# Kernel tuning notes

Measured on AMD Instinct MI355X. Metric: run time of the kernel, lower is better.

Reference implementation:

```python
"""Hybrid interleaved decoder trunk: differential attention (layer 0) and multi-head latent attention (layer 1), each followed by a dense SwiGLU FFN, with sandwich RMSNorm.

Inputs:
  x          (BATCH, SEQ, D_MODEL) float32 residual stream
  positions  (BATCH, SEQ) int32 absolute token positions (contiguous, random start offset)
  weights    per-layer / per-mixer parameters (see setup_inputs)
Output:
  (BATCH, SEQ, D_MODEL) residual stream after DEPTH layers.
"""
import math
import jax, jax.numpy as jnp
from jax import lax

D_MODEL = 2048
BATCH = 1
SEQ = 16384
DEPTH = 2

N_MIXERS = 2
N_DIFF_LAYERS = (DEPTH + 1) // 2
N_MLA_LAYERS = DEPTH // 2

DIFF_HEAD_DIM = 128
DIFF_V_DIM = 2 * DIFF_HEAD_DIM
DIFF_HEADS = D_MODEL // DIFF_V_DIM
DIFF_QK_WIDTH = 2 * DIFF_HEADS * DIFF_HEAD_DIM
DIFF_QKV_WIDTH = 2 * DIFF_QK_WIDTH + DIFF_HEADS * DIFF_V_DIM

MLA_HEADS = D_MODEL // 128
MLA_Q_LORA = 512
MLA_KV_LORA = 512
MLA_NOPE_DIM = 128
MLA_ROPE_DIM = 64
MLA_V_DIM = 128
MLA_DOWN_WIDTH = MLA_Q_LORA + MLA_KV_LORA + MLA_ROPE_DIM
ROPE_THETA = 10000.0

def _round_up(n, m):
    return ((n + m - 1) // m) * m
FFN_HIDDEN = _round_up(-(-8 * D_MODEL // 3), 256)

Q_BLOCK = 128
EPS = 1e-6


def _rmsnorm(x, g):
    xf = x.astype(jnp.float32)
    y = xf * lax.rsqrt(jnp.mean(xf * xf, axis=-1, keepdims=True) + EPS)
    return (y * g.astype(jnp.float32)).astype(x.dtype)


def _seq_blocks(t):
    b, h, s, d = t.shape
    return t.reshape(b, h, s // Q_BLOCK, Q_BLOCK, d).transpose(2, 0, 1, 3, 4)


def _unblock(o):
    nb, b, h, qb, d = o.shape
    return o.transpose(1, 2, 0, 3, 4).reshape(b, h, nb * qb, d)


def _pos_blocks(positions):
    b, s = positions.shape
    return positions.reshape(b, s // Q_BLOCK, Q_BLOCK).transpose(1, 0, 2)


def _causal_mask(blk, s):
    q_idx = blk * Q_BLOCK + jnp.arange(Q_BLOCK)
    k_idx = jnp.arange(s)
    return k_idx[None, :] <= q_idx[:, None]


def _masked_softmax(scores, causal):
    return jax.nn.softmax(jnp.where(causal, scores, -jnp.inf), axis=-1)


def _alibi_slopes(n_heads):
    return jnp.exp2(-8.0 * jnp.arange(1, n_heads + 1, dtype=jnp.float32) / n_heads)


def _rope_tables(positions, dim):
    inv_freq = ROPE_THETA ** (-jnp.arange(0, dim, 2, dtype=jnp.float32) / dim)
    ang = positions.astype(jnp.float32)[..., None] * inv_freq
    return jnp.cos(ang), jnp.sin(ang)


def _apply_rope(x, cos, sin):
    x1, x2 = jnp.split(x, 2, axis=-1)
    cos = cos.astype(x.dtype)
    sin = sin.astype(x.dtype)
    return jnp.concatenate([x1 * cos - x2 * sin, x2 * cos + x1 * sin], axis=-1)


def _diff_attention(h, w_qkv, lam, subln, w_o, positions, layer_idx):
    """Differential attention with ALiBi. h: (B, S, D) -> (B, S, D)."""
    b, s, _ = h.shape
    H, dk, dv = DIFF_HEADS, DIFF_HEAD_DIM, DIFF_V_DIM
    qkv = h @ w_qkv
    q, k, v = jnp.split(qkv, [DIFF_QK_WIDTH, 2 * DIFF_QK_WIDTH], axis=-1)
    q = q.reshape(b, s, H, 2, dk).transpose(0, 2, 3, 1, 4)
    k = k.reshape(b, s, H, 2, dk).transpose(0, 2, 3, 1, 4)
    v = v.reshape(b, s, H, dv).transpose(0, 2, 1, 3)
    q1, q2 = q[:, :, 0], q[:, :, 1]
    k1, k2 = k[:, :, 0], k[:, :, 1]

    lambda_init = 0.8 - 0.6 * math.exp(-0.3 * layer_idx)
    lf = lam.astype(jnp.float32)
    lam_full = jnp.exp(jnp.sum(lf[0] * lf[1])) - jnp.exp(jnp.sum(lf[2] * lf[3])) + lambda_init
    slopes = _alibi_slopes(H)
    scale = dk ** -0.5
    pos_k = positions.astype(jnp.float32)

    def block(args):
        blk, q1b, q2b, pq = args
        dist = jnp.abs(pq.astype(jnp.float32)[:, :, None] - pos_k[:, None, :])
        bias = -slopes[None, :, None, None] * dist[:, None]
        causal = _causal_mask(blk, s)
        s1 = jnp.einsum('bhqd,bhkd->bhqk', q1b, k1).astype(jnp.float32) * scale + bias
        s2 = jnp.einsum('bhqd,bhkd->bhqk', q2b, k2).astype(jnp.float32) * scale + bias
        p = _masked_softmax(s1, causal) - lam_full * _masked_softmax(s2, causal)
        return jnp.einsum('bhqk,bhkd->bhqd', p.astype(v.dtype), v)

    nb = s // Q_BLOCK
    o = lax.map(block, (jnp.arange(nb), _seq_blocks(q1), _seq_blocks(q2), _pos_blocks(positions)))
    o = _unblock(o)
    o = _rmsnorm(o, subln) * (1.0 - lambda_init)
    o = o.transpose(0, 2, 1, 3).reshape(b, s, H * dv)
    return o @ w_o


def _mla(h, w_down, q_norm, kv_norm, w_uq, w_ukv, w_o, positions):
    """Multi-head latent attention with decoupled rotary key. h: (B, S, D) -> (B, S, D)."""
    b, s, _ = h.shape
    H = MLA_HEADS
    c = h @ w_down
    cq, ckv, k_rope = jnp.split(c, [MLA_Q_LORA, MLA_Q_LORA + MLA_KV_LORA], axis=-1)
    q = (_rmsnorm(cq, q_norm) @ w_uq).reshape(b, s, H, MLA_NOPE_DIM + MLA_ROPE_DIM)
    kv = (_rmsnorm(ckv, kv_norm) @ w_ukv).reshape(b, s, H, MLA_NOPE_DIM + MLA_V_DIM)
    q_nope, q_rope = jnp.split(q, [MLA_NOPE_DIM], axis=-1)
    k_nope, v = jnp.split(kv, [MLA_NOPE_DIM], axis=-1)

    cos, sin = _rope_tables(positions, MLA_ROPE_DIM)
    q_rope = _apply_rope(q_rope, cos[:, :, None], sin[:, :, None])
    k_rope = _apply_rope(k_rope, cos, sin)

    q_nope = q_nope.transpose(0, 2, 1, 3)
    q_rope = q_rope.transpose(0, 2, 1, 3)
    k_nope = k_nope.transpose(0, 2, 1, 3)
    v = v.transpose(0, 2, 1, 3)
    scale = (MLA_NOPE_DIM + MLA_ROPE_DIM) ** -0.5

    def block(args):
        blk, qnb, qrb = args
        causal = _causal_mask(blk, s)
        sc = (jnp.einsum('bhqd,bhkd->bhqk', qnb, k_nope)
              + jnp.einsum('bhqr,bkr->bhqk', qrb, k_rope)).astype(jnp.float32) * scale
        p = _masked_softmax(sc, causal)
        return jnp.einsum('bhqk,bhkd->bhqd', p.astype(v.dtype), v)

    nb = s // Q_BLOCK
    o = lax.map(block, (jnp.arange(nb), _seq_blocks(q_nope), _seq_blocks(q_rope)))
    o = _unblock(o).transpose(0, 2, 1, 3).reshape(b, s, H * MLA_V_DIM)
    return o @ w_o


def _swiglu(h, w_in, w_out):
    g, u = jnp.split(h @ w_in, [FFN_HIDDEN], axis=-1)
    return (jax.nn.silu(g) * u) @ w_out


def setup_inputs(seed: int = 0) -> dict:
    key = jax.random.key(seed)
    ks = jax.random.split(key, 16)
    f32 = jnp.float32

    def dense(k, shape, fan_in):
        return jax.random.normal(k, shape, f32) * fan_in ** -0.5

    def gain(k, shape):
        return 1.0 + 0.02 * jax.random.normal(k, shape, f32)

    x = jax.random.normal(ks[0], (BATCH, SEQ, D_MODEL), f32)
    offset = jax.random.randint(ks[1], (BATCH, 1), 0, 4096, dtype=jnp.int32)
    positions = offset + jnp.arange(SEQ, dtype=jnp.int32)[None, :]
    norm_gains = gain(ks[2], (DEPTH, 4, D_MODEL))

    diff_w_qkv = dense(ks[3], (N_DIFF_LAYERS, D_MODEL, DIFF_QKV_WIDTH), D_MODEL)
    diff_lambda = 0.1 * jax.random.normal(ks[4], (N_DIFF_LAYERS, 4, DIFF_HEAD_DIM), f32)
    diff_subln = gain(ks[5], (N_DIFF_LAYERS, DIFF_V_DIM))
    diff_w_o = dense(ks[6], (N_DIFF_LAYERS, DIFF_HEADS * DIFF_V_DIM, D_MODEL), DIFF_HEADS * DIFF_V_DIM)

    mla_w_down = dense(ks[7], (N_MLA_LAYERS, D_MODEL, MLA_DOWN_WIDTH), D_MODEL)
    mla_q_norm = gain(ks[8], (N_MLA_LAYERS, MLA_Q_LORA))
    mla_kv_norm = gain(ks[9], (N_MLA_LAYERS, MLA_KV_LORA))
    mla_w_uq = dense(ks[10], (N_MLA_LAYERS, MLA_Q_LORA, MLA_HEADS * (MLA_NOPE_DIM + MLA_ROPE_DIM)), MLA_Q_LORA)
    mla_w_ukv = dense(ks[11], (N_MLA_LAYERS, MLA_KV_LORA, MLA_HEADS * (MLA_NOPE_DIM + MLA_V_DIM)), MLA_KV_LORA)
    mla_w_o = dense(ks[12], (N_MLA_LAYERS, MLA_HEADS * MLA_V_DIM, D_MODEL), MLA_HEADS * MLA_V_DIM)

    ffn_w_in = dense(ks[13], (DEPTH, D_MODEL, 2 * FFN_HIDDEN), D_MODEL)
    ffn_w_out = dense(ks[14], (DEPTH, FFN_HIDDEN, D_MODEL), FFN_HIDDEN)

    return {"x": x, "positions": positions, "norm_gains": norm_gains,
            "diff_w_qkv": diff_w_qkv, "diff_lambda": diff_lambda, "diff_subln": diff_subln, "diff_w_o": diff_w_o,
            "mla_w_down": mla_w_down, "mla_q_norm": mla_q_norm, "mla_kv_norm": mla_kv_norm,
            "mla_w_uq": mla_w_uq, "mla_w_ukv": mla_w_ukv, "mla_w_o": mla_w_o,
            "ffn_w_in": ffn_w_in, "ffn_w_out": ffn_w_out}


def reference(x, positions, norm_gains, diff_w_qkv, diff_lambda, diff_subln, diff_w_o,
              mla_w_down, mla_q_norm, mla_kv_norm, mla_w_uq, mla_w_ukv, mla_w_o,
              ffn_w_in, ffn_w_out):
    for i in range(DEPTH):
        g = norm_gains[i]
        hm = _rmsnorm(x, g[0])
        j = i // N_MIXERS
        if i % N_MIXERS == 0:
            y = _diff_attention(hm, diff_w_qkv[j], diff_lambda[j], diff_subln[j], diff_w_o[j], positions, i)
        else:
            y = _mla(hm, mla_w_down[j], mla_q_norm[j], mla_kv_norm[j], mla_w_uq[j], mla_w_ukv[j], mla_w_o[j], positions)
        x = x + _rmsnorm(y, g[1])
        y = _swiglu(_rmsnorm(x, g[2]), ffn_w_in[i], ffn_w_out[i])
        x = x + _rmsnorm(y, g[3])
    return x
```

## Files before the change

### kernel.hip

```cpp
#include <hip/hip_runtime.h>
#include <hip/hip_cooperative_groups.h>
#include <cstdio>
#include <cstdint>
#include <cmath>
#include <cstring>
namespace cg = cooperative_groups;

namespace pg8 {
#define PG8_LAS __attribute__((address_space(3)))
typedef unsigned short bf16_t;
typedef short bf16x8 __attribute__((ext_vector_type(8)));
typedef float f32x4 __attribute__((ext_vector_type(4)));
typedef unsigned u32x4 __attribute__((ext_vector_type(4)));
constexpr int BM = 256, BK = 64, HALF = 128, HTB = HALF * BK * 2  , STAGE_BYTES = 8 * HTB, NXCD = 8, WGM = 8;

__host__ __device__ __forceinline__ int lds_byte(int r, int c) { const int st = (r >> 4) * 2 + (c >> 5), rr = r & 15, cc = c & 31, ob = rr * 64 + cc * 2; return st * 1024 + (ob ^ (((ob >> 9) & 1) << 5)); }
__host__ __device__ __forceinline__ void stage_rc(int b, int& R, int& C) { const int st = b / 1024, sb = b % 1024, swz = sb ^ (((sb >> 9) & 1) << 5); R = (st >> 1) * 16 + swz / 64; C = (st & 1) * 32 + (swz % 64) / 2; }
__host__ __device__ __forceinline__ int perm32(int rho) { const int n = rho >> 4, i = rho & 15; return 8 * (i >> 2) + 4 * n + (i & 3); }

struct Unit { int pm, pn; };
struct Gemm { const bf16_t* A; const bf16_t* Bt; int M, N, K; };

struct StaticOrder {
    int nM, nN, nwg, G, c;
// ... 265 lines not shown

struct Args {
    const bf16_t* Q; int qpitch;
    const bf16_t* K; int kpitch;
    const bf16_t* K2; int k2pitch;
    const bf16_t* V; int vpitch;
    const float* posf;
    float c1, slope2;
    const float* kmaxt; const float* pmaxt; const float* pmint;
};

#define ATT_WAITV(n) asm volatile("s_waitcnt vmcnt(" #n ")" ::: "memory")
template <int MODE>
__device__ __forceinline__ float attn_run(ALAS unsigned char* lds, const Args& A, int q0, f32x16 (&o)[Cfg<MODE>::DV / 32]) {
    constexpr int DQK = Cfg<MODE>::DQK, DV = Cfg<MODE>::DV, NKB = DQK / 64, NDB = DV / 32, NSTEP = DQK / 16;
    constexpr int KBYTES = 64 * DQK * 2, VBYTES = 64 * DV * 2, KOFF = 0, VOFF = 2 * KBYTES, POSOFF = 2 * KBYTES + 3 * VBYTES;
    constexpr int VBATCH = VBYTES / 8192;
    static_assert(POSOFF + 512 <= 131072 + 2048, "attention LDS");
    const int tid = threadIdx.x, lane = tid & 63, r32 = lane & 31, hi = lane >> 5; const int wid = __builtin_amdgcn_readfirstlane(tid >> 6);
    const int grp = wid >> 2;
    const int qrow0 = q0 + 32 * wid, qidx = qrow0 + r32;
    const int NT = (q0 + 256) / 64;
    bf16x8 qr[NSTEP];
    { const bf16_t* qp = A.Q + (size_t)qidx * A.qpitch + 8 * hi;
#pragma unroll
      for (int s = 0; s < NSTEP; ++s) qr[s] = *(const bf16x8*)(qp + 16 * s); }
    const float pqf = (MODE == 0) ? A.posf[qidx] : 0.f;
    const int krow_ = tid >> 3, kch_ = (tid & 7) ^ ((krow_ >> 1) & 7);
    const unsigned kofs = (unsigned)(krow_ * A.kpitch + kch_ * 8) * 2u;
    const unsigned k2ofs = (MODE == 1) ? (unsigned)(krow_ * A.k2pitch + kch_ * 8) * 2u : 0u;
    const unsigned vofs = (unsigned)((((tid >> 5) / NDB) * 8 + ((tid >> 2) & 7)) * A.vpitch + ((tid >> 5) % NDB) * 32 + (tid & 3) * 8) * 2u;
    auto issueK = [&](int t, int) {
        const unsigned dst = (unsigned)__builtin_amdgcn_readfirstlane((int)(unsigned)(uintptr_t)(lds + KOFF + (t & 1) * KBYTES + wid * 1024));
        const char* kb0 = (const char*)(A.K + (size_t)t * 64 * A.kpitch) + kofs;
        glds16(kb0, dst); glds16(kb0 + 128, dst + 8192);
        if (MODE == 1) glds16((const char*)(A.K2 + (size_t)t * 64 * A.k2pitch) + k2ofs, dst + 16384);
        if (MODE == 0) { if (lane < 16) glds16(A.posf + t * 64 + lane * 4, (unsigned)__builtin_amdgcn_readfirstlane((int)(unsigned)(uintptr_t)(lds + POSOFF + (t & 1) * 256))); }
    };
    auto issueV = [&](int t, int) {
        const unsigned dst = (unsigned)__builtin_amdgcn_readfirstlane((int)(unsigned)(uintptr_t)(lds + VOFF + (t % 3) * VBYTES + wid * 1024));
        const char* vb0 = (const char*)(A.V + (size_t)t * 64 * A.vpitch) + vofs;
#pragma unroll
        for (int rd = 0; rd < VBATCH; ++rd) glds16(vb0 + (size_t)rd * (128 / NDB) * A.vpitch * 2, dst + rd * 8192);
    };
    { int tq = tid; asm volatile("" : "+v"(tq)); issueK(0, tq); issueV(0, tq); }
#pragma unroll
    for (int db = 0; db < NDB; ++db)
#pragma unroll
        for (int r = 0; r < 16; ++r) o[db][r] = 0.f;
    float mrun = -1.0e30f, lrun = 0.f;
    const float k2 = (MODE == 0) ? A.slope2 / A.c1 : 0.f;
    bf16x8 pa[4];
#pragma unroll
    for (int i = 0; i < 4; ++i) pa[i] = (bf16x8){0, 0, 0, 0, 0, 0, 0, 0};

    auto qks = [&](int t, int tq) {
        if (64 * t > qrow0 + 31) return;
        const int lq = tq & 63, r32q = lq & 31, hiq = lq >> 5;
        const int koff = r32q * 128, kx = (r32q >> 1) & 7;
        const ALAS unsigned char* kbuf = lds + KOFF + (t & 1) * KBYTES;
        f32x16 s0, s1;
#pragma unroll
        for (int r = 0; r < 16; ++r) { s0[r] = 0.f; s1[r] = 0.f; }
        __builtin_amdgcn_s_setprio(2);
#pragma unroll
        for (int s = 0; s < NSTEP; ++s) {
            const int kb = s >> 2, ch = 2 * (s & 3) + hiq;
            const ALAS unsigned char* p = kbuf + kb * 8192 + koff + ((ch ^ kx) * 16);
            const bf16x8 k0 = *(const ALAS bf16x8*)p, k1 = *(const ALAS bf16x8*)(p + 4096);
            s0 = __builtin_amdgcn_mfma_f32_32x32x16_bf16(k0, qr[s], s0, 0, 0, 0);
            s1 = __builtin_amdgcn_mfma_f32_32x32x16_bf16(k1, qr[s], s1, 0, 0, 0);

        }
        __builtin_amdgcn_s_setprio(0);
        if (MODE == 0) {
            const ALAS float* pk = (const ALAS float*)(lds + POSOFF + (t & 1) * 256);
#pragma unroll
            for (int g = 0; g < 4; ++g) {
                const f32x4 p0 = *(const ALAS f32x4*)(pk + 8 * g + 4 * hiq), p1 = *(const ALAS f32x4*)(pk + 32 + 8 * g + 4 * hiq);
#pragma unroll
                for (int j = 0; j < 4; ++j) {
                    s0[4 * g + j] = __builtin_fmaf(-k2, __builtin_fabsf(pqf - p0[j]), s0[4 * g + j]);
                    s1[4 * g + j] = __builtin_fmaf(-k2, __builtin_fabsf(pqf - p1[j]), s1[4 * g + j]);
                }
            }
        }
        if (64 * t + 63 > qrow0) {
#pragma unroll
            for (int r = 0; r < 16; ++r) { const int kv = 64 * t + crow(r, hi); if (kv > qidx) s0[r] = -INFINITY; if (kv + 32 > qidx) s1[r] = -INFINITY; }
        }
        if (MODE == 1) asm volatile("s_nop 15\n\ts_nop 7" : "+v"(s0), "+v"(s1));
        float mx = rowmax32(s0, s1);
        { auto rr = __builtin_amdgcn_permlane32_swap(__float_as_uint(mx), __float_as_uint(mx), false, false); mx = __builtin_fmaxf(__uint_as_float(rr[0]), __uint_as_float(rr[1])); }
        if (__any(mx > mrun)) {
            const float mnew = __builtin_fmaxf(mrun, mx);
            const float alpha = __builtin_amdgcn_exp2f((mrun - mnew) * A.c1);
            mrun = mnew; lrun *= alpha;
#pragma unroll
            for (int db = 0; db < NDB; ++db)
#pragma unroll
                for (int r = 0; r < 16; ++r) o[db][r] *= alpha;
        }
        const float nm = -mrun * A.c1;
        lrun += exp_sum32(s0, s1, A.c1, nm);
        { u32x4 w;
          w.x = cvtpk(s0[0], s0[1]); w.y = cvtpk(s0[2], s0[3]); w.z = cvtpk(s0[4], s0[5]); w.w = cvtpk(s0[6], s0[7]); pa[0] = __builtin_bit_cast(bf16x8, w);
          w.x = cvtpk(s0[8], s0[9]); w.y = cvtpk(s0[10], s0[11]); w.z = cvtpk(s0[12], s0[13]); w.w = cvtpk(s0[14], s0[15]); pa[1] = __builtin_bit_cast(bf16x8, w);
          w.x = cvtpk(s1[0], s1[1]); w.y = cvtpk(s1[2], s1[3]); w.z = cvtpk(s1[4], s1[5]); w.w = cvtpk(s1[6], s1[7]); pa[2] = __builtin_bit_cast(bf16x8, w);
          w.x = cvtpk(s1[8], s1[9]); w.y = cvtpk(s1[10], s1[11]); w.z = cvtpk(s1[12], s1[13]); w.w = cvtpk(s1[14], s1[15]); pa[3] = __builtin_bit_cast(bf16x8, w); }
    };
    auto pv = [&](int t, int tq) {
        if (64 * t > qrow0 + 31) return;
        const int lq = tq & 63, hiq = lq >> 5;
        const int voff = (4 * hiq + ((lq & 15) >> 2)) * 64 + ((lq >> 4) & 1) * 32 + (lq & 3) * 8;
        const ALAS unsigned char* vbuf = lds + VOFF + (t % 3) * VBYTES;
#pragma unroll
        for (int db = 0; db < NDB; ++db) {
#pragma unroll
            for (int ks = 0; ks < 4; ++ks) {
                const ALAS unsigned char* vp = vbuf + ((2 * ks) * NDB + db) * 512 + voff;
                const s16x4 lo = vtr(vp), hh = vtr(vp + NDB * 512);
                const bf16x8 vf = (bf16x8){lo[0], lo[1], lo[2], lo[3], hh[0], hh[1], hh[2], hh[3]};
                o[db] = __builtin_amdgcn_mfma_f32_32x32x16_bf16(vf, pa[ks], o[db], 0, 0, 0);
            }

        }
    };
    if (grp == 0) {
        for (int t = 0; t <= NT; ++t) {
            ATT_WAITV(0);
            __builtin_amdgcn_s_barrier();
            asm volatile("" ::: "memory");
            int tq = tid; asm volatile("" : "+v"(tq));
            if (t + 1 < NT) { issueK(t + 1, tq); issueV(t + 1, tq); }
            if (t < NT) { qks(t, tq); pv(t, tq); }
        }
    } else {
        for (int t = 0; t <= NT; ++t) {
            ATT_WAITV(0);
            __builtin_amdgcn_s_barrier();
            asm volatile("" ::: "memory");
            int tq = tid; asm volatile("" : "+v"(tq));
            if (t + 1 < NT) { issueK(t + 1, tq); issueV(t + 1, tq); }
            if (t >= 1) pv(t - 1, tq);
            if (t < NT) qks(t, tq);
        }
    }
    asm volatile("s_waitcnt lgkmcnt(0)" ::: "memory");
    __syncthreads();
    const float lt = lrun + __shfl_xor(lrun, 32);
    return 1.0f / lt;
}

constexpr int PR_K = 0, PR_V = 32768, PR_POS = 131072, PR_P = 131072 + 512, PR_AL = PR_P + 16384, PR_FLAG = PR_AL + 1024, PR_X = PR_FLAG + 256, PR_BND = PR_X + 4096, PR_STOP = PR_BND + 3072, PR_END = PR_STOP + 64;
__device__ __forceinline__ float attn_diff_pair(ALAS unsigned char* lds, const Args& A, int q0, f32x16 (&o)[4]) {
    const int tid = threadIdx.x, lane = tid & 63, r32 = lane & 31, hi = lane >> 5; const int wid = __builtin_amdgcn_readfirstlane(tid >> 6);
    const int pw = wid & 3;
    const bool prod = wid < 4;
    const int qrow0 = q0 + 32 * pw, qidx = qrow0 + r32;
    const int NT = (q0 + 128) / 64;
    bf16x8 qr[8];
    float pqs = 0.f, qn = 0.f;
    if (prod) {
        const bf16_t* qp = A.Q + (size_t)qidx * A.qpitch + 8 * hi;
#pragma unroll
        for (int s = 0; s < 8; ++s) qr[s] = *(const bf16x8*)(qp + 16 * s);
        pqs = A.posf[qidx];
        float ssq = 0.f;
#pragma unroll
        for (int s = 0; s < 8; ++s)
#pragma unroll
            for (int j = 0; j < 8; ++j) { const float v = __uint_as_float(((unsigned)(unsigned short)qr[s][j]) << 16); ssq += v * v; }
        ssq += __shfl_xor(ssq, 32);
        qn = sqrtf(ssq) * 1.002f;
    } else {
#pragma unroll
        for (int s = 0; s < 8; ++s) qr[s] = (bf16x8){0, 0, 0, 0, 0, 0, 0, 0};
    }
    const int l0 = tid - 256;
    const unsigned kofs = (unsigned)((l0 >> 3) * A.kpitch + (((l0 & 7) ^ ((l0 >> 4) & 7)) * 8)) * 2u;
    const unsigned vofs = (unsigned)(((l0 >> 2) & 7) * A.vpitch + (l0 >> 5) * 32 + (l0 & 3) * 8) * 2u;
    auto issueKV = [&](int t, int st) {
        const char* kb = (const char*)(A.K + (size_t)t * 64 * A.kpitch) + kofs;
        const char* vbp = (const char*)(A.V + (size_t)t * 64 * A.vpitch) + vofs;
        const unsigned kdst = (unsigned)__builtin_amdgcn_readfirstlane((int)(unsigned)(uintptr_t)(lds + PR_K + (st & 1) * 16384 + (wid - 4) * 1024));
        const unsigned vdst = (unsigned)__builtin_amdgcn_readfirstlane((int)(unsigned)(uintptr_t)(lds + PR_V + (st % 3) * 32768 + (wid - 4) * 1024));
#pragma unroll
        for (int v = 0; v < 2; ++v) { const char* ksrc = kb + (size_t)v * 32 * A.kpitch * 2;
            glds16(ksrc, kdst + v * 4096); glds16(ksrc + 128, kdst + v * 4096 + 8192); }
        if (lane < 16) glds16(A.posf + t * 64 + lane * 4, (unsigned)__builtin_amdgcn_readfirstlane((int)(unsigned)(uintptr_t)(lds + PR_POS + (st & 1) * 256)));
#pragma unroll
        for (int v = 0; v < 2; ++v)
#pragma unroll
            for (int rd = 0; rd < 4; ++rd) glds16(vbp + (size_t)(v * 8 + rd * 16) * A.vpitch * 2, vdst + v * 4096 + rd * 8192);
    };
    if (!prod) issueKV(NT - 1, 0);
    ALAS float* bnd = (ALAS float*)(lds + PR_BND);
    volatile ALAS unsigned* stopw = (volatile ALAS unsigned*)(lds + PR_STOP);
    if (wid == 4) {
        f32x4 km = *((const f32x4*)A.kmaxt + lane), px = *((const f32x4*)A.pmaxt + lane), pn = *((const f32x4*)A.pmint + lane);
        km.y = __builtin_fmaxf(km.x, km.y); km.z = __builtin_fmaxf(km.y, km.z); km.w = __builtin_fmaxf(km.z, km.w);
        px.y = __builtin_fmaxf(px.x, px.y); px.z = __builtin_fmaxf(px.y, px.z); px.w = __builtin_fmaxf(px.z, px.w);
        pn.y = __builtin_fminf(pn.x, pn.y); pn.z = __builtin_fminf(pn.y, pn.z); pn.w = __builtin_fminf(pn.z, pn.w);
        float tk = km.w, tx = px.w, tn = pn.w;
#pragma unroll
        for (int d = 1; d < 64; d <<= 1) { const float a = __shfl_up(tk, d), b = __shfl_up(tx, d), c = __shfl_up(tn, d); if (lane >= d) { tk = __builtin_fmaxf(tk, a); tx = __builtin_fmaxf(tx, b); tn = __builtin_fminf(tn, c); } }
        float ek = __shfl_up(tk, 1), ex = __shfl_up(tx, 1), en = __shfl_up(tn, 1);
        if (lane == 0) { ek = 0.f; ex = -3.0e38f; en = 3.0e38f; }
#pragma unroll
        for (int j = 0; j < 4; ++j) { km[j] = __builtin_fmaxf(km[j], ek); px[j] = __builtin_fmaxf(px[j], ex); pn[j] = __builtin_fminf(pn[j], en); }
        *((ALAS f32x4*)bnd + lane) = km; *((ALAS f32x4*)(bnd + 256) + lane) = px; *((ALAS f32x4*)(bnd + 512) + lane) = pn;
        if (lane < 8) stopw[lane] = 0u;
    }
    int nsteps = NT;
    volatile ALAS unsigned* flagp = (volatile ALAS unsigned*)(lds + PR_FLAG) + pw;
    if (prod && lane == 0) *flagp = 0u;
#pragma unroll
    for (int db = 0; db < 4; ++db)
#pragma unroll
        for (int r = 0; r < 16; ++r) o[db][r] = 0.f;
    float mrun = -1.0e30f, lrun = 0.f;
    bf16x8 pa[4];
#pragma unroll
    for (int i = 0; i < 4; ++i) pa[i] = (bf16x8){0, 0, 0, 0, 0, 0, 0, 0};
    ALAS unsigned char* pslot = lds + PR_P + pw * 4096 + lane * 16;
    ALAS float* aslot = (ALAS float*)(lds + PR_AL + pw * 256) + lane;
#define ATT_FENCE() __builtin_amdgcn_sched_barrier(0)
    bf16x8 fa[4], fb[4];
    f32x16 s0, s1;
    auto ldK = [&](bf16x8 (&f)[4], int b, const ALAS unsigned char* kbuf, int koff, int kx, int hiq) {
#pragma unroll
        for (int i = 0; i < 2; ++i) { const int s = 2 * b + i, kb = s >> 2, ch = 2 * (s & 3) + hiq;
            const ALAS unsigned char* p = kbuf + kb * 8192 + koff + ((ch ^ kx) * 16);
            f[2 * i] = *(const ALAS bf16x8*)p; f[2 * i + 1] = *(const ALAS bf16x8*)(p + 4096); }
    };
    auto mmK = [&](const bf16x8 (&f)[4], int b) {
#pragma unroll
        for (int i = 0; i < 2; ++i) { const int s = 2 * b + i;
            if (s == 0) { const f32x16 z = {0.f, 0.f, 0.f, 0.f, 0.f, 0.f, 0.f, 0.f, 0.f, 0.f, 0.f, 0.f, 0.f, 0.f, 0.f, 0.f};
                s0 = __builtin_amdgcn_mfma_f32_32x32x16_bf16(f[0], qr[0], z, 0, 0, 0); s1 = __builtin_amdgcn_mfma_f32_32x32x16_bf16(f[1], qr[0], z, 0, 0, 0); }
            else {
            s0 = __builtin_amdgcn_mfma_f32_32x32x16_bf16(f[2 * i], qr[s], s0, 0, 0, 0);
            s1 = __builtin_amdgcn_mfma_f32_32x32x16_bf16(f[2 * i + 1], qr[s], s1, 0, 0, 0); } }
    };
    auto ldV = [&](bf16x8 (&f)[4], int ks, const ALAS unsigned char* vb) {
#pragma unroll
        for (int db = 0; db < 4; ++db) { const ALAS unsigned char* vp = vb + ((2 * ks) * 8 + db) * 512;
            const s16x4 lo = vtr(vp), hh = vtr(vp + 8 * 512);
            f[db] = (bf16x8){lo[0], lo[1], lo[2], lo[3], hh[0], hh[1], hh[2], hh[3]}; }
    };
    auto mmV = [&](const bf16x8 (&f)[4], int ks) {
#pragma unroll
        for (int db = 0; db < 4; ++db) o[db] = __builtin_amdgcn_mfma_f32_32x32x16_bf16(f[db], pa[ks], o[db], 0, 0, 0);
    };
    if (prod) {
        __builtin_amdgcn_s_setprio(3);
        for (int it = 0; it <= nsteps; ++it) {
            __builtin_amdgcn_s_barrier();
            asm volatile("" ::: "memory");
            if (it >= 1) { const unsigned sv = stopw[((it - 1) & 1) * 4] & stopw[((it - 1) & 1) * 4 + 1] & stopw[((it - 1) & 1) * 4 + 2] & stopw[((it - 1) & 1) * 4 + 3];
                if (__builtin_amdgcn_readfirstlane((int)sv) != 0 && it < nsteps) nsteps = it; }
            const int t = NT - 1 - it;
            int tq = tid; asm volatile("" : "+v"(tq));
            const bool act = (it < nsteps) && (64 * t <= qrow0 + 31);
            const bool actp = (it >= 1) && (64 * (t + 1) <= qrow0 + 31);
            const int lq = tq & 63, r32q = lq & 31, hiq = lq >> 5;
            const int koff = r32q * 128, kx = (r32q >> 1) & 7;
            const int voff = (4 * hiq + ((lq & 15) >> 2)) * 64 + ((lq >> 4) & 1) * 32 + (lq & 3) * 8;
            const ALAS unsigned char* kbuf = lds + PR_K + (it & 1) * 16384;
            const ALAS unsigned char* vb = lds + PR_V + ((it + 2) % 3) * 32768 + voff;
            if (act) {
                ldK(fa, 0, kbuf, koff, kx, hiq); ldK(fb, 1, kbuf, koff, kx, hiq); ATT_FENCE();
                mmK(fa, 0); ATT_FENCE(); ldK(fa, 2, kbuf, koff, kx, hiq); ATT_FENCE();
                mmK(fb, 1); ATT_FENCE(); ldK(fb, 3, kbuf, koff, kx, hiq); ATT_FENCE();
                mmK(fa, 2); ATT_FENCE();
            }
            if (actp) { ldV(fa, 0, vb); ATT_FENCE(); }
            if (act) { mmK(fb, 3); ATT_FENCE(); }
            if (actp) {
                ldV(fb, 1, vb); ATT_FENCE();
                mmV(fa, 0); ATT_FENCE(); ldV(fa, 2, vb); ATT_FENCE();
                mmV(fb, 1); ATT_FENCE(); ldV(fb, 3, vb); ATT_FENCE();
                mmV(fa, 2); ATT_FENCE(); mmV(fb, 3); ATT_FENCE();
            }
            if (act) {
                const ALAS float* pk = (const ALAS float*)(lds + PR_POS + (it & 1) * 256);
                const f32x4 pq4 = {pqs, pqs, pqs, pqs};
#pragma unroll
                for (int g = 0; g < 4; ++g) {
                    const f32x4 p0 = *(const ALAS f32x4*)(pk + 8 * g + 4 * hiq), p1 = *(const ALAS f32x4*)(pk + 32 + 8 * g + 4 * hiq);
                    const f32x4 d0 = pq4 - p0, d1 = pq4 - p1;
#pragma unroll
                    for (int j = 0; j < 4; ++j) {
                        s0[4 * g + j] = s0[4 * g + j] - __builtin_fabsf(d0[j]);
                        s1[4 * g + j] = s1[4 * g + j] - __builtin_fabsf(d1[j]);
                    }
                }
                if (64 * t + 63 > qrow0) {
#pragma unroll
                    for (int r = 0; r < 16; ++r) { const int kv = 64 * t + crow(r, hi); if (kv > qidx) s0[r] = -INFINITY; if (kv + 32 > qidx) s1[r] = -INFINITY; }
                }
                float mx = rowmax32(s0, s1);
                { auto rr = __builtin_amdgcn_permlane32_swap(__float_as_uint(mx), __float_as_uint(mx), false, false); mx = __builtin_fmaxf(__uint_as_float(rr[0]), __uint_as_float(rr[1])); }
                float alpha = 1.0f;
                if (__any(mx > mrun)) {
                    const float mnew = __builtin_fmaxf(mrun, mx);
// ... 281 lines not shown
            if (r < I_DOWN) return CvtItem{P.m_wdown, Wdown, 2048, 1088, 0, r}; r -= I_DOWN;
            if (r < I_UQ) return CvtItem{P.m_wuq, Wuq, 512, 3072, 2, r}; r -= I_UQ;
            if (r < I_UKV) return CvtItem{P.m_wukv, Wukv, 512, 4096, 0, r}; r -= I_UKV;
            if (r < I_MO) return CvtItem{P.m_wo, Wmo, 2048, 2048, 0, r}; r -= I_MO;
            if (r < 2 * I_FIN) { const int l = r / I_FIN; return CvtItem{P.f_win + (size_t)l * 2048 * 11264, Wfin + (size_t)l * 11264 * 2048, 2048, 11264, 1, r % I_FIN}; } r -= 2 * I_FIN;
            { const int l = r / I_FOUT; return CvtItem{P.f_wout + (size_t)l * 5632 * 2048, Wfout + (size_t)l * 2048 * 5632, 5632, 2048, 0, r % I_FOUT}; }
        };
        if (gw < NITEMS) {
            f32x4 wa[8], wb[8];
            CvtItem cur = decode(gw); cvt_load(cur, lane, wa);
            for (int it = gw;;) {
                const int nx = it + NGW; const bool hn = nx < NITEMS;
                CvtItem nxt = cur;
                if (hn) { nxt = decode(nx); cvt_load(nxt, lane, wb); }
                cvt_finish(cur, lane, wa, scr);
                if (!hn) break;
#pragma unroll
                for (int i = 0; i < 8; ++i) wa[i] = wb[i];
                cur = nxt; it = nx;
            }
        }
        if (bx == 0 && tid == 0) *(unsigned*)(ws + WS_CTR) = 0u;
        for (int i = bx * NTHREADS + tid; i < (1280 - 1088) * 2048 / 8; i += G * NTHREADS) *((u32x4v*)(Wdown + (size_t)1088 * 2048) + i) = (u32x4v){0u, 0u, 0u, 0u};
        for (int i = bx * NTHREADS + tid; i < S; i += G * NTHREADS) { const float pf = (float)P.pos[i]; POSF[i] = pf;
#pragma unroll
            for (int h = 0; h < 8; ++h) POSF[(h + 1) * S + i] = pf * (11.313708498984761f * __builtin_amdgcn_exp2f(-(float)(h + 1))); }
        for (int m = gw; m < S; m += NGW) { f32x4 v[8]; load_row(P.x + (size_t)m * DM, lane, v); norm_store_bf16(v, P.gains, HB + (size_t)m * DM, lane); }
    }
    SEAM(0);
    if (IN(1)) { pg8::EpiQKV E{CB, CB + (size_t)16 * S * 128, CB + (size_t)32 * S * 128, S}; run_gemm(lds, HB, Wqkv, 6144, 2048, E);
        xcd_barrier(xbar);
        float* KMAXT = (float*)(ws + WS_KMAXT); float* PMAXT = (float*)(ws + WS_PMAXT); float* PMINT = (float*)(ws + WS_PMINT);
        const bf16* Kh = CB + (size_t)16 * S * 128;
        for (int task = gw; task < 16 * 256; task += NGW) {
            const u32x4v* kr = (const u32x4v*)(Kh + ((size_t)(task >> 8) * S + (size_t)(task & 255) * 64 + lane) * 128);
            float ssq = 0.f;
#pragma unroll
            for (int i = 0; i < 16; ++i) { const u32x4v w = kr[i];
#pragma unroll
                for (int j = 0; j < 4; ++j) { const float a = __uint_as_float(w[j] << 16), b = __uint_as_float(w[j] & 0xffff0000u); ssq += a * a + b * b; } }
#pragma unroll
            for (int o = 1; o < 64; o <<= 1) ssq = __builtin_fmaxf(ssq, __shfl_xor(ssq, o));
            if (lane == 0) KMAXT[task] = sqrtf(ssq) * 1.002f;
        }
        for (int task = gw; task < 8 * 256; task += NGW) {
            const float v = POSF[(size_t)((task >> 8) + 1) * S + (task & 255) * 64 + lane];
            float mx = v, mn = v;
#pragma unroll
            for (int o = 1; o < 64; o <<= 1) { mx = __builtin_fmaxf(mx, __shfl_xor(mx, o)); mn = __builtin_fminf(mn, __shfl_xor(mn, o)); }
            if (lane == 0) { PMAXT[task] = mx; PMINT[task] = mn; }
        }
    }
    SEAM(1);
    if (IN(2)) {
        _Float16* OX = (_Float16*)(ws + WS_E);
        const int r32 = lane & 31, hi = lane >> 5, pw = wave & 3, dvo = (wave >> 2) * 128;
        {
            unsigned* ctr = (unsigned*)(ws + WS_CTR);
            volatile LAS unsigned* ub = (volatile LAS unsigned*)(lds + att::PR_X + 2048);
            const float* KMAXT = (const float*)(ws + WS_KMAXT); const float* PMAXT = (const float*)(ws + WS_PMAXT); const float* PMINT = (const float*)(ws + WS_PMINT);
            for (;;) {
                if (tid == 0) *ub = atomicAdd(ctr, 1u);
                __syncthreads();
                const unsigned u = *ub;
                __syncthreads();
                if (u >= 2048u) break;
                const int head = 7 - (int)(u >> 8), qb = 127 - (int)((u & 255u) >> 1), sm = (int)(u & 1u), q0 = qb * 128;
                const int qidx = q0 + 32 * pw + r32;
                att::Args A; A.Q = CB + (size_t)(head * 2 + sm) * S * 128; A.qpitch = 128; A.K = CB + (size_t)16 * S * 128 + (size_t)(head * 2 + sm) * S * 128; A.kpitch = 128; A.K2 = nullptr; A.k2pitch = 0;
                A.V = CB + (size_t)32 * S * 128 + (size_t)head * S * 256; A.vpitch = 256; A.posf = POSF + (size_t)(head + 1) * S; A.c1 = 0.08838834764831845f * 1.4426950408889634f; A.slope2 = 0.f;
                A.kmaxt = KMAXT + (head * 2 + sm) * 256; A.pmaxt = PMAXT + head * 256; A.pmint = PMINT + head * 256;
                att::f32x16 o[4];
                const float inv = att::attn_diff_pair(lds, A, q0, o);
                _Float16* orow = OX + (size_t)sm * S * DM + (size_t)qidx * DM + head * 256 + dvo + 4 * hi;
#pragma unroll
                for (int db = 0; db < 4; ++db)
#pragma unroll
                    for (int g = 0; g < 4; ++g) {
                        typedef _Float16 h4 __attribute__((ext_vector_type(4)));
                        h4 w; w[0] = (_Float16)(o[db][4 * g] * inv); w[1] = (_Float16)(o[db][4 * g + 1] * inv); w[2] = (_Float16)(o[db][4 * g + 2] * inv); w[3] = (_Float16)(o[db][4 * g + 3] * inv);
                        *(h4*)(orow + 32 * db + 8 * g) = w; }
            }
        }
        xcd_barrier(xbar);
        {
            float lam_full;
            { const float* L = P.d_lam; const float a = L[lane] * L[128 + lane] + L[64 + lane] * L[192 + lane], b = L[256 + lane] * L[384 + lane] + L[320 + lane] * L[448 + lane];
              lam_full = __expf(wave_sum(a)) - __expf(wave_sum(b)) + 0.2f; }
            typedef _Float16 h4 __attribute__((ext_vector_type(4)));
            const f32x4 gg = *((const f32x4*)P.d_subln + lane);
            for (int it = gw; it < S * 8; it += NGW) {
                const size_t off = (size_t)it * 256 + lane * 4;
                const h4 a = *(const h4*)(OX + off), b = *(const h4*)(OX + (size_t)S * DM + off);
                f32x4 v; v.x = (float)a[0] - lam_full * (float)b[0]; v.y = (float)a[1] - lam_full * (float)b[1]; v.z = (float)a[2] - lam_full * (float)b[2]; v.w = (float)a[3] - lam_full * (float)b[3];
                const float ss = wave_sum((v.x * v.x + v.y * v.y) + (v.z * v.z + v.w * v.w));
                const float rs = 0.8f / sqrtf(ss * (1.0f / 256.0f) + EPS);
                u32x2v w; w.x = pk2(v.x * rs * gg.x, v.y * rs * gg.y); w.y = pk2(v.z * rs * gg.z, v.w * rs * gg.w);
                *(u32x2v*)(HB + off) = w;
            }
        }
    }
    SEAM(2);
    if (IN(3)) { pg8::EpiBf16 E{YH, DM}; run_gemm(lds, HB, Wdo, 2048, 2048, E); }
    SEAM(3);
    if (IN(4)) row_phase(P.x, YH, P.gains + 1 * DM, P.gains + 2 * DM, P.out, HB, gw, NGW, lane);
    SEAM(4);
    if (IN(5)) { pg8::EpiSwiGLU E{CB, FF}; run_gemm(lds, HB, Wfin, 11264, 2048, E); }
    SEAM(5);
    if (IN(6)) { pg8::EpiBf16 E{YH, DM}; run_gemm(lds, CB, Wfout, 2048, FF, E); }
    SEAM(6);
    if (IN(7)) row_phase(P.out, YH, P.gains + 3 * DM, P.gains + 4 * DM, P.out, HB, gw, NGW, lane);
    SEAM(7);
    if (IN(8)) { pg8::EpiF32 E{YB, 1280}; run_gemm(lds, HB, Wdown, 1280, 2048, E); }
    SEAM(8);
    if (IN(9)) {
        for (int m = gw; m < S; m += NGW) {
            const float* c = YB + (size_t)m * 1280;
#pragma unroll
            for (int part = 0; part < 2; ++part) {
                const f32x4 a = *((const f32x4*)(c + part * 512) + lane), b = *((const f32x4*)(c + part * 512) + 64 + lane);
                const float ss = wave_sum((a.x * a.x + a.y * a.y) + (a.z * a.z + a.w * a.w) + (b.x * b.x + b.y * b.y) + (b.z * b.z + b.w * b.w));
                const float rs = 1.0f / sqrtf(ss * (1.0f / 512.0f) + EPS);
                const float* gn = part == 0 ? P.m_qn : P.m_kvn; bf16* dst = (part == 0 ? CQN : CKVN) + (size_t)m * 512;
                const f32x4 ga = *((const f32x4*)gn + lane), gb = *((const f32x4*)gn + 64 + lane);
                u32x2v w; w.x = pk2(a.x * rs * ga.x, a.y * rs * ga.y); w.y = pk2(a.z * rs * ga.z, a.w * rs * ga.w); *((u32x2v*)dst + lane) = w;
                w.x = pk2(b.x * rs * gb.x, b.y * rs * gb.y); w.y = pk2(b.z * rs * gb.z, b.w * rs * gb.w); *((u32x2v*)dst + 64 + lane) = w;
            }
            if (lane < 32) {
                const float ang = POSF[m] * P.inv_freq[lane];
                const float cc = cosf(ang), sn = sinf(ang);
                const float x1 = c[1024 + lane], x2 = c[1056 + lane];
                KROPE[(size_t)m * 64 + lane] = (bf16)f2bf(x1 * cc - x2 * sn); KROPE[(size_t)m * 64 + 32 + lane] = (bf16)f2bf(x2 * cc + x1 * sn);
                CS[(size_t)m * 64 + lane] = cc; CS[(size_t)m * 64 + 32 + lane] = sn;
            }
        }
    }
    SEAM(9);
    bf16* QB2 = CB; bf16* KVB = CB + (size_t)S * 3072;
    if (IN(10)) {
        { pg8::EpiQRope E{QB2, CS}; run_gemm(lds, CQN, Wuq, 3072, 512, E); }
        { pg8::EpiBf16 E{KVB, 4096}; run_gemm(lds, CKVN, Wukv, 4096, 512, E); }
    }
    SEAM(10);
    if (IN(11)) {
        const int r32 = lane & 31, hi = lane >> 5;
        for (int pr = vcu; pr < 16 * 32; pr += G) {
            const int head = pr >> 5, sidx = pr & 31;
            for (int half = 0; half < 2; ++half) {
                const int qb = half == 0 ? 63 - sidx : sidx, q0 = qb * 256;
                const int qidx = q0 + 32 * wave + r32;
                att::Args A; A.Q = QB2 + head * 192; A.qpitch = 3072; A.K = KVB + head * 256; A.kpitch = 4096; A.K2 = KROPE; A.k2pitch = 64;
                A.V = KVB + head * 256 + 128; A.vpitch = 4096; A.posf = nullptr; A.c1 = 0.07216878364870323f * 1.4426950408889634f; A.slope2 = 0.f; A.kmaxt = nullptr; A.pmaxt = nullptr; A.pmint = nullptr;
                att::f32x16 o[4];
                const float inv = att::attn_run<1>(lds, A, q0, o);
                bf16* orow = HB + (size_t)qidx * DM + head * 128 + 4 * hi;
#pragma unroll
                for (int db = 0; db < 4; ++db)
#pragma unroll
                    for (int g = 0; g < 4; ++g) { u32x2v w; w.x = pk2(o[db][4 * g] * inv, o[db][4 * g + 1] * inv); w.y = pk2(o[db][4 * g + 2] * inv, o[db][4 * g + 3] * inv);
                        *(u32x2v*)(orow + 32 * db + 8 * g) = w; }
            }
        }
    }
    SEAM(11);
    if (IN(12)) { pg8::EpiBf16 E{YH, DM}; run_gemm(lds, HB, Wmo, 2048, 2048, E); }
    SEAM(12);
    if (IN(13)) row_phase(P.out, YH, P.gains + 5 * DM, P.gains + 6 * DM, P.out, HB, gw, NGW, lane);
    SEAM(13);
    if (IN(14)) { pg8::EpiSwiGLU E{CB, FF}; run_gemm(lds, HB, Wfin + (size_t)11264 * 2048, 11264, 2048, E); }
    SEAM(14);
    if (IN(15)) { pg8::EpiBf16 E{YH, DM}; run_gemm(lds, CB, Wfout + (size_t)2048 * 5632, 2048, FF, E); }
    SEAM(15);
    if (IN(16)) row_phase(P.out, YH, P.gains + 7 * DM, nullptr, P.out, nullptr, gw, NGW, lane);
#undef IN
#undef SEAM
}

constexpr int N_PHASES = 17;
#ifndef MK_MULTI
#define MK_MULTI 0
#endif
extern "C" void kernel_launch(void* const* d_in, const int* in_sizes, int n_in, void* d_out, int out_size, void* d_ws, size_t ws_size, hipStream_t stream) {
    static int grid = 0;
    if (grid == 0) {
        if (n_in != 15 || in_sizes[0] != S * DM || out_size != S * DM || ws_size < WS_END) { fprintf(stderr, "kernel_launch: unexpected shapes / workspace (n_in %d, in0 %d, out %d, ws %zu < %zu)\n", n_in, n_in > 0 ? in_sizes[0] : -1, out_size, ws_size, (size_t)WS_END); grid = -1; return; }
        int dev = 0, cus = 0, per_cu = 0;
        hipGetDevice(&dev); hipDeviceGetAttribute(&cus, hipDeviceAttributeMultiprocessorCount, dev);
        if (hipFuncSetAttribute((const void*)fwd_mega, hipFuncAttributeMaxDynamicSharedMemorySize, LDS_BYTES) != hipSuccess) { fprintf(stderr, "kernel_launch: hipFuncSetAttribute failed\n"); grid = -1; return; }
        if (hipOccupancyMaxActiveBlocksPerMultiprocessor(&per_cu, (const void*)fwd_mega, NTHREADS, LDS_BYTES) != hipSuccess || per_cu < 1) { fprintf(stderr, "kernel_launch: occupancy query gave %d\n", per_cu); per_cu = 1; (void)hipGetLastError(); }
        grid = cus * 1;
    }
    if (grid < 0) return;
    if (hipMemsetAsync((char*)d_ws + WS_BAR, 0, XCD_BAR_WORDS * 4, stream) != hipSuccess) { fprintf(stderr, "kernel_launch: hipMemsetAsync of the barrier words failed\n"); return; }
    Params p; memset(&p, 0, sizeof(p));
    p.x = (const float*)d_in[0]; p.pos = (const int*)d_in[1]; p.gains = (const float*)d_in[2]; p.d_wqkv = (const float*)d_in[3]; p.d_lam = (const float*)d_in[4]; p.d_subln = (const float*)d_in[5];
    p.d_wo = (const float*)d_in[6]; p.m_wdown = (const float*)d_in[7]; p.m_qn = (const float*)d_in[8]; p.m_kvn = (const float*)d_in[9]; p.m_wuq = (const float*)d_in[10]; p.m_wukv = (const float*)d_in[11];
    p.m_wo = (const float*)d_in[12]; p.f_win = (const float*)d_in[13]; p.f_wout = (const float*)d_in[14]; p.out = (float*)d_out; p.ws = (unsigned char*)d_ws;
    for (int i = 0; i < 32; ++i) p.inv_freq[i] = (float)pow(10000.0, -(double)(2 * i) / 64.0);
#if MK_MULTI
    for (int ph = 0; ph < N_PHASES; ++ph) { p.ph_lo = ph; p.ph_hi = ph + 1; void* args[] = {&p};
        hipError_t e = hipLaunchCooperativeKernel((const void*)fwd_mega, dim3(grid), dim3(NTHREADS), args, LDS_BYTES, stream);
        if (e != hipSuccess) { fprintf(stderr, "cooperative launch failed: %s\n", hipGetErrorString(e)); return; } }
#else
    p.ph_lo = 0; p.ph_hi = N_PHASES; void* args[] = {&p};
    hipError_t e = hipLaunchCooperativeKernel((const void*)fwd_mega, dim3(grid), dim3(NTHREADS), args, LDS_BYTES, stream);
    if (e != hipSuccess) fprintf(stderr, "cooperative launch failed: %s (grid %d)\n", hipGetErrorString(e), grid);
#endif
}
```

Baseline: 5.982 ms.

## Add lagged-PV MLA attention kernel interleaving softmax with previous tile's PV MFMAs

```diff
diff --git a/kernel.hip b/kernel.hip
--- a/kernel.hip
+++ b/kernel.hip
@@ -441,6 +441,167 @@
     return 1.0f / lt;
 }
 
+__device__ __forceinline__ float attn_mla_lag(ALAS unsigned char* lds, const Args& A, int q0, f32x16 (&o)[4]) {
+    constexpr int KBYTES = 24576, VBYTES = 16384, KOFF = 0, VOFF = 2 * KBYTES, NSTEP = 12, NDB = 4;
+    const int tid = threadIdx.x, lane = tid & 63, r32 = lane & 31, hi = lane >> 5; const int wid = __builtin_amdgcn_readfirstlane(tid >> 6);
+    const int qrow0 = q0 + 32 * wid, qidx = qrow0 + r32;
+    const int NT = (q0 + 256) / 64, ta = qrow0 >> 6;
+    bf16x8 qr[NSTEP];
+    { const bf16_t* qp = A.Q + (size_t)qidx * A.qpitch + 8 * hi;
+#pragma unroll
+      for (int s = 0; s < NSTEP; ++s) qr[s] = *(const bf16x8*)(qp + 16 * s); }
+    const int krow_ = tid >> 3, kch_ = (tid & 7) ^ ((krow_ >> 1) & 7);
+    const unsigned kofs = (unsigned)(krow_ * A.kpitch + kch_ * 8) * 2u;
+    const unsigned k2ofs = (unsigned)(krow_ * A.k2pitch + kch_ * 8) * 2u;
+    const unsigned vofs = (unsigned)((((tid >> 5) / NDB) * 8 + ((tid >> 2) & 7)) * A.vpitch + ((tid >> 5) % NDB) * 32 + (tid & 3) * 8) * 2u;
+    auto issueK = [&](int t) {
+        const unsigned dst = (unsigned)__builtin_amdgcn_readfirstlane((int)(unsigned)(uintptr_t)(lds + KOFF + (t & 1) * KBYTES + wid * 1024));
+        const char* kb0 = (const char*)(A.K + (size_t)t * 64 * A.kpitch) + kofs;
+        glds16(kb0, dst); glds16(kb0 + 128, dst + 8192);
+        glds16((const char*)(A.K2 + (size_t)t * 64 * A.k2pitch) + k2ofs, dst + 16384);
+    };
+    auto issueV = [&](int t) {
+        const unsigned dst = (unsigned)__builtin_amdgcn_readfirstlane((int)(unsigned)(uintptr_t)(lds + VOFF + (t & 1) * VBYTES + wid * 1024));
+        const char* vb0 = (const char*)(A.V + (size_t)t * 64 * A.vpitch) + vofs;
+        glds16(vb0, dst); glds16(vb0 + (size_t)32 * A.vpitch * 2, dst + 8192);
+    };
+#pragma unroll
+    for (int db = 0; db < NDB; ++db)
+#pragma unroll
+        for (int r = 0; r < 16; ++r) o[db][r] = 0.f;
+    float mrun = -1.0e30f, lrun = 0.f;
+    bf16x8 pa[4];
+#pragma unroll
+    for (int i = 0; i < 4; ++i) pa[i] = (bf16x8){0, 0, 0, 0, 0, 0, 0, 0};
+    const int koff = r32 * 128, kx = (r32 >> 1) & 7;
+    const int voff = (4 * hi + ((lane & 15) >> 2)) * 64 + ((lane >> 4) & 1) * 32 + (lane & 3) * 8;
+    f32x16 s0, s1;
+    auto qk = [&](int t) {
+        const ALAS unsigned char* kbuf = lds + KOFF + (t & 1) * KBYTES;
+        const f32x16 z = {0.f, 0.f, 0.f, 0.f, 0.f, 0.f, 0.f, 0.f, 0.f, 0.f, 0.f, 0.f, 0.f, 0.f, 0.f, 0.f};
+#pragma unroll
+        for (int s = 0; s < NSTEP; ++s) {
+            const int kb = s >> 2, ch = 2 * (s & 3) + hi;
+            const ALAS unsigned char* p = kbuf + kb * 8192 + koff + ((ch ^ kx) * 16);
+            const bf16x8 k0 = *(const ALAS bf16x8*)p, k1 = *(const ALAS bf16x8*)(p + 4096);
+            s0 = __builtin_amdgcn_mfma_f32_32x32x16_bf16(k0, qr[s], s == 0 ? z : s0, 0, 0, 0);
+            s1 = __builtin_amdgcn_mfma_f32_32x32x16_bf16(k1, qr[s], s == 0 ? z : s1, 0, 0, 0);
+        }
+        asm volatile("s_nop 15\n\ts_nop 7" : "+v"(s0), "+v"(s1));
+    };
+    auto pvl = [&](int t) {
+        const ALAS unsigned char* vbuf = lds + VOFF + (t & 1) * VBYTES;
+#pragma unroll
+        for (int db = 0; db < NDB; ++db) {
+#pragma unroll
+            for (int ks = 0; ks < 4; ++ks) {
+                const ALAS unsigned char* vp = vbuf + ((2 * ks) * NDB + db) * 512 + voff;
+                const s16x4 lo = vtr(vp), hh = vtr(vp + NDB * 512);
+                const bf16x8 vf = (bf16x8){lo[0], lo[1], lo[2], lo[3], hh[0], hh[1], hh[2], hh[3]};
+                o[db] = __builtin_amdgcn_mfma_f32_32x32x16_bf16(vf, pa[ks], o[db], 0, 0, 0);
+            }
+        }
+    };
+    auto packp = [&]() {
+        u32x4 w;
+        w.x = cvtpk(s0[0], s0[1]); w.y = cvtpk(s0[2], s0[3]); w.z = cvtpk(s0[4], s0[5]); w.w = cvtpk(s0[6], s0[7]); pa[0] = __builtin_bit_cast(bf16x8, w);
+        w.x = cvtpk(s0[8], s0[9]); w.y = cvtpk(s0[10], s0[11]); w.z = cvtpk(s0[12], s0[13]); w.w = cvtpk(s0[14], s0[15]); pa[1] = __builtin_bit_cast(bf16x8, w);
+        w.x = cvtpk(s1[0], s1[1]); w.y = cvtpk(s1[2], s1[3]); w.z = cvtpk(s1[4], s1[5]); w.w = cvtpk(s1[6], s1[7]); pa[2] = __builtin_bit_cast(bf16x8, w);
+        w.x = cvtpk(s1[8], s1[9]); w.y = cvtpk(s1[10], s1[11]); w.z = cvtpk(s1[12], s1[13]); w.w = cvtpk(s1[14], s1[15]); pa[3] = __builtin_bit_cast(bf16x8, w);
+    };
+    auto top = [&](int t) {
+        ATT_WAITV(0);
+        __builtin_amdgcn_s_barrier();
+        asm volatile("" ::: "memory");
+        if (t + 1 < NT) issueK(t + 1);
+        if (t < NT) issueV(t);
+    };
+    auto gen = [&](int t) {
+        top(t);
+        const bool act = t <= ta && t < NT;
+        if (act) qk(t);
+        if (t >= 1 && t - 1 <= ta) pvl(t - 1);
+        if (act) {
+            if (64 * t + 63 > qrow0) {
+#pragma unroll
+                for (int r = 0; r < 16; ++r) { const int kv = 64 * t + crow(r, hi); if (kv > qidx) s0[r] = -INFINITY; if (kv + 32 > qidx) s1[r] = -INFINITY; }
+            }
+            float mx = rowmax32(s0, s1);
+            { auto rr = __builtin_amdgcn_permlane32_swap(__float_as_uint(mx), __float_as_uint(mx), false, false); mx = __builtin_fmaxf(__uint_as_float(rr[0]), __uint_as_float(rr[1])); }
+            if (__any(mx > mrun)) {
+                const float mnew = __builtin_fmaxf(mrun, mx);
+                const float alpha = __builtin_amdgcn_exp2f((mrun - mnew) * A.c1);
+                mrun = mnew; lrun *= alpha;
+#pragma unroll
+                for (int db = 0; db < NDB; ++db)
+#pragma unroll
+                    for (int r = 0; r < 16; ++r) o[db][r] *= alpha;
+            }
+            lrun += exp_sum32(s0, s1, A.c1, -mrun * A.c1);
+            packp();
+        }
+    };
+    issueK(0);
+    gen(0);
+#pragma unroll 1
+    for (int t = 1; t < ta; ++t) {
+        top(t);
+        qk(t);
+        float alpha;
+        {
+            const ALAS unsigned char* vbuf = lds + VOFF + ((t - 1) & 1) * VBYTES;
+#define MLA_PVM(i) do { const int ks_ = (i) >> 2, db_ = (i) & 3; const ALAS unsigned char* vp_ = vbuf + ((2 * ks_) * NDB + db_) * 512 + voff; \
+            const s16x4 lo_ = vtr(vp_), hh_ = vtr(vp_ + NDB * 512); const bf16x8 vf_ = (bf16x8){lo_[0], lo_[1], lo_[2], lo_[3], hh_[0], hh_[1], hh_[2], hh_[3]}; \
+            o[db_] = __builtin_amdgcn_mfma_f32_32x32x16_bf16(vf_, pa[ks_], o[db_], 0, 0, 0); } while (0)
+#define MLA_F() __builtin_amdgcn_sched_barrier(0)
+#define MLA_EXPS(r) do { f32x2 a_ = (f32x2){s0[r], s0[r + 1]} * A.c1 + nm, b_ = (f32x2){s1[r], s1[r + 1]} * A.c1 + nm; \
+            a_.x = __builtin_amdgcn_exp2f(a_.x); a_.y = __builtin_amdgcn_exp2f(a_.y); b_.x = __builtin_amdgcn_exp2f(b_.x); b_.y = __builtin_amdgcn_exp2f(b_.y); \
+            s0[r] = a_.x; s0[r + 1] = a_.y; s1[r] = b_.x; s1[r + 1] = b_.y; acc += a_; acc += b_; } while (0)
+            float ma, mb;
+            MLA_PVM(0); ma = max3f(s0[0], s0[1], s1[0]); mb = max3f(s0[2], s0[3], s1[1]); ma = max3f(ma, s1[2], s1[3]); ma = max3f(ma, s0[4], s0[5]); mb = max3f(mb, s0[6], s0[7]); ma = max3f(ma, s1[4], s1[5]); MLA_F();
+            MLA_PVM(1); mb = max3f(mb, s1[6], s1[7]); ma = max3f(ma, s0[8], s0[9]); mb = max3f(mb, s0[10], s0[11]); ma = max3f(ma, s1[8], s1[9]); mb = max3f(mb, s1[10], s1[11]); ma = max3f(ma, s0[12], s0[13]); MLA_F();
+            MLA_PVM(2); mb = max3f(mb, s0[14], s0[15]); ma = max3f(ma, s1[12], s1[13]); mb = max3f(mb, s1[14], s1[15]); float mx = max3f(ma, mb, mb); MLA_F();
+            MLA_PVM(3);
+            { auto rr = __builtin_amdgcn_permlane32_swap(__float_as_uint(mx), __float_as_uint(mx), false, false); mx = __builtin_fmaxf(__uint_as_float(rr[0]), __uint_as_float(rr[1])); }
+            const float mnew = __builtin_fmaxf(mrun, mx);
+            alpha = __builtin_amdgcn_exp2f((mrun - mnew) * A.c1);
+            mrun = mnew;
+            const float nm = -mrun * A.c1;
+            f32x2 acc = {0.f, 0.f};
+            MLA_F();
+            MLA_PVM(4); MLA_EXPS(0); MLA_F();
+            MLA_PVM(5); MLA_EXPS(2); MLA_F();
+            MLA_PVM(6); MLA_EXPS(4); MLA_F();
+            MLA_PVM(7); MLA_EXPS(6); MLA_F();
+            MLA_PVM(8); MLA_EXPS(8); MLA_F();
+            MLA_PVM(9); MLA_EXPS(10); MLA_F();
+            MLA_PVM(10); MLA_EXPS(12); MLA_F();
+            MLA_PVM(11); MLA_EXPS(14); MLA_F();
+            MLA_PVM(12); lrun = __builtin_fmaf(lrun, alpha, acc.x + acc.y);
+            { u32x4 w; w.x = cvtpk(s0[0], s0[1]); w.y = cvtpk(s0[2], s0[3]); w.z = cvtpk(s0[4], s0[5]); w.w = cvtpk(s0[6], s0[7]); pa[0] = __builtin_bit_cast(bf16x8, w); } MLA_F();
+            MLA_PVM(13); { u32x4 w; w.x = cvtpk(s0[8], s0[9]); w.y = cvtpk(s0[10], s0[11]); w.z = cvtpk(s0[12], s0[13]); w.w = cvtpk(s0[14], s0[15]); pa[1] = __builtin_bit_cast(bf16x8, w); } MLA_F();
+            MLA_PVM(14); { u32x4 w; w.x = cvtpk(s1[0], s1[1]); w.y = cvtpk(s1[2], s1[3]); w.z = cvtpk(s1[4], s1[5]); w.w = cvtpk(s1[6], s1[7]); pa[2] = __builtin_bit_cast(bf16x8, w); } MLA_F();
+            MLA_PVM(15); MLA_F();
+            { u32x4 w; w.x = cvtpk(s1[8], s1[9]); w.y = cvtpk(s1[10], s1[11]); w.z = cvtpk(s1[12], s1[13]); w.w = cvtpk(s1[14], s1[15]); pa[3] = __builtin_bit_cast(bf16x8, w); }
+#undef MLA_PVM
+#undef MLA_F
+#undef MLA_EXPS
+        }
+        __builtin_amdgcn_sched_barrier(0);
+        if (__any(alpha != 1.0f)) {
+#pragma unroll
+            for (int db = 0; db < NDB; ++db)
+#pragma unroll
+                for (int r = 0; r < 16; ++r) o[db][r] *= alpha;
+        }
+    }
+#pragma unroll 1
+    for (int t = (ta > 1 ? ta : 1); t <= NT; ++t) gen(t);
+    asm volatile("s_waitcnt lgkmcnt(0)" ::: "memory");
+    __syncthreads();
+    const float lt = lrun + __shfl_xor(lrun, 32);
+    return 1.0f / lt;
+}
 constexpr int PR_K = 0, PR_V = 32768, PR_POS = 131072, PR_P = 131072 + 512, PR_AL = PR_P + 16384, PR_FLAG = PR_AL + 1024, PR_X = PR_FLAG + 256, PR_BND = PR_X + 4096, PR_STOP = PR_BND + 3072, PR_END = PR_STOP + 64;
 __device__ __forceinline__ float attn_diff_pair(ALAS unsigned char* lds, const Args& A, int q0, f32x16 (&o)[4]) {
     const int tid = threadIdx.x, lane = tid & 63, r32 = lane & 31, hi = lane >> 5; const int wid = __builtin_amdgcn_readfirstlane(tid >> 6);
@@ -1028,7 +1189,7 @@
                 att::Args A; A.Q = QB2 + head * 192; A.qpitch = 3072; A.K = KVB + head * 256; A.kpitch = 4096; A.K2 = KROPE; A.k2pitch = 64;
                 A.V = KVB + head * 256 + 128; A.vpitch = 4096; A.posf = nullptr; A.c1 = 0.07216878364870323f * 1.4426950408889634f; A.slope2 = 0.f; A.kmaxt = nullptr; A.pmaxt = nullptr; A.pmint = nullptr;
                 att::f32x16 o[4];
-                const float inv = att::attn_run<1>(lds, A, q0, o);
+                const float inv = att::attn_mla_lag(lds, A, q0, o);
                 bf16* orow = HB + (size_t)qidx * DM + head * 128 + 4 * hi;
 #pragma unroll
                 for (int db = 0; db < 4; ++db)
```

After: 5.865 ms. No clear change (-1.9%).
